# Performance work log

Hardware: AMD Instinct MI355X
Metric: run time of the kernel (lower is better)

The kernel has to match this reference:

```python
"""One inference step of a 2-layer YOCO-style hybrid decoder trunk (chunked spatial-gating MLP layer, then a sliding-window GQA layer with attention sinks reading a single shared K/V), run for a prompt group and a sample group with the same weights.

Inputs:
  x_prompt  (BATCH, SEQ, D_MODEL)          new sequences, positions 0..SEQ-1
  x_sample  (DEC_BATCH, DEC_SEQ, D_MODEL)  new tokens at positions PAST_LEN..PAST_LEN+DEC_SEQ-1
  cache_k   (DEC_BATCH, BUF_LEN, N_KV_HEADS, HEAD_DIM)  shared rotated keys of the last BUF_LEN=min(WINDOW,PAST_LEN) positions
  cache_v   (DEC_BATCH, BUF_LEN, N_KV_HEADS, HEAD_DIM)  shared values of the same positions
  weights (see setup_inputs)
Outputs (tuple):
  y_prompt        (BATCH, SEQ, D_MODEL)
  y_sample        (DEC_BATCH, DEC_SEQ, D_MODEL)
  new_k_prompt    (BATCH, min(WINDOW,SEQ), N_KV_HEADS, HEAD_DIM)        window buffer left by the prompt
  new_v_prompt    (BATCH, min(WINDOW,SEQ), N_KV_HEADS, HEAD_DIM)
  new_k_sample    (DEC_BATCH, min(WINDOW,PAST_LEN+DEC_SEQ), N_KV_HEADS, HEAD_DIM)  rolled window buffer
  new_v_sample    (DEC_BATCH, min(WINDOW,PAST_LEN+DEC_SEQ), N_KV_HEADS, HEAD_DIM)
  new_av_sample   (N_A_LAYERS, DEC_BATCH, DEC_SEQ, A_WIDTH)  normalised v rows of the new (partial) 128-chunk
"""
import jax, jax.numpy as jnp
from jax import lax

D_MODEL = 1024
BATCH = 8
SEQ = 2048
DEPTH = 2
DEC_BATCH = 128
DEC_SEQ = 1
PAST_LEN = 8192

N_A_LAYERS = DEPTH // 2
N_B_LAYERS = DEPTH - N_A_LAYERS
CHUNK = 128
A_WIDTH = 2 * D_MODEL
A_GROUPS = 8
A_GROUP_DIM = A_WIDTH // A_GROUPS
HEAD_DIM = 64
N_HEADS = D_MODEL // HEAD_DIM
N_KV_HEADS = 4
GQA_GROUP = N_HEADS // N_KV_HEADS
WINDOW = 128
Q_BLOCK = 128
ROT_DIM = HEAD_DIM // 4
ROPE_THETA = 500000.0
EPS = 1e-5
BUF_LEN = min(WINDOW, PAST_LEN)


def rms_norm(x, g):
    xf = x.astype(jnp.float32)
    y = xf * lax.rsqrt(jnp.mean(xf * xf, axis=-1, keepdims=True) + EPS)
    return (y * g.astype(jnp.float32)).astype(x.dtype)


def rotary(x, start):
    L = x.shape[1]
    pos = (start + jnp.arange(L)).astype(jnp.float32)
    inv = ROPE_THETA ** (-jnp.arange(0, ROT_DIM, 2, dtype=jnp.float32) / ROT_DIM)
    ang = pos[:, None] * inv[None, :]
    cos = jnp.cos(ang)[None, :, None, :]
    sin = jnp.sin(ang)[None, :, None, :]
    xr = x[..., :ROT_DIM].astype(jnp.float32)
    x1, x2 = xr[..., :ROT_DIM // 2], xr[..., ROT_DIM // 2:]
    rot = jnp.concatenate([x1 * cos - x2 * sin, x2 * cos + x1 * sin], axis=-1).astype(x.dtype)
    return jnp.concatenate([rot, x[..., ROT_DIM:]], axis=-1)


def chunk_gmlp_mixer(h, norm_g, w_in, v_norm_g, w_s, b_s, w_out):
    B, L, _ = h.shape
    xn = rms_norm(h, norm_g)
    proj = jnp.einsum('bld,de->ble', xn, w_in)
    u, v, gate = jnp.split(proj, 3, axis=-1)
    v = rms_norm(v, v_norm_g)
    cl = CHUNK if L >= CHUNK else L
    n = -(-L // cl)
    pad = n * cl - L
    vp = jnp.pad(v, ((0, 0), (0, pad), (0, 0))).reshape(B, n, cl, A_GROUPS, A_GROUP_DIM)
    causal = jnp.tril(jnp.ones((cl, cl), dtype=bool))
    ws = jnp.where(causal[None], w_s[:, :cl, :cl], 0)
    z = jnp.einsum('gij,bnjgc->bnigc', ws, vp) + b_s[:, :cl].T[None, None, :, :, None]
    z = z.reshape(B, n * cl, A_WIDTH)[:, :L]
    y = u * z * jax.nn.silu(gate)
    return jnp.einsum('ble,ed->bld', y, w_out), v


def shared_kv(h, kv_norm, w_kv, start):
    B, L, _ = h.shape
    xn = rms_norm(h, kv_norm)
    kv = jnp.einsum('bld,de->ble', xn, w_kv)
    k, v = jnp.split(kv, 2, axis=-1)
    k = rotary(k.reshape(B, L, N_KV_HEADS, HEAD_DIM), start)
    return k, v.reshape(B, L, N_KV_HEADS, HEAD_DIM)


def sliding_window_attention(q, k_ext, v_ext, sinks, start):
    B, L = q.shape[:2]
    qb = Q_BLOCK if L >= Q_BLOCK else L
    n = -(-L // qb)
    pad = n * qb - L
    q = jnp.pad(q, ((0, 0), (0, pad), (0, 0), (0, 0))).reshape(B, n, qb, N_KV_HEADS, GQA_GROUP, HEAD_DIM)
    k_ext = jnp.pad(k_ext, ((0, 0), (0, pad), (0, 0), (0, 0)))
    v_ext = jnp.pad(v_ext, ((0, 0), (0, pad), (0, 0), (0, 0)))
    span = WINDOW + qb
    idx = (jnp.arange(n) * qb)[:, None] + jnp.arange(span)[None, :]
    kb = k_ext[:, idx]
    vb = v_ext[:, idx]
    s = jnp.einsum('bnqkgd,bnskd->bnkgqs', q, kb, preferred_element_type=jnp.float32) * (HEAD_DIM ** -0.5)
    i = jnp.arange(qb)[:, None]
    j = jnp.arange(span)[None, :]
    band = (j >= i) & (j <= WINDOW + i)
    key_pos = start - WINDOW + idx
    valid = band[None] & (key_pos >= 0)[:, None, :]
    s = jnp.where(valid[None, :, None, None], s, -jnp.inf)
    sink = jnp.broadcast_to(sinks.astype(jnp.float32).reshape(1, 1, N_KV_HEADS, GQA_GROUP, 1, 1), s.shape[:-1] + (1,))
    p = jax.nn.softmax(jnp.concatenate([s, sink], axis=-1), axis=-1)[..., :-1]
    o = jnp.einsum('bnkgqs,bnskd->bnqkgd', p.astype(v_ext.dtype), vb)
    return o.reshape(B, n * qb, N_HEADS * HEAD_DIM)[:, :L]


def swa_mixer(h, k_ext, v_ext, start, norm_g, w_in, sinks, w_out):
    B, L, _ = h.shape
    xn = rms_norm(h, norm_g)
    proj = jnp.einsum('bld,de->ble', xn, w_in)
    q, gate = jnp.split(proj, 2, axis=-1)
    q = rotary(q.reshape(B, L, N_HEADS, HEAD_DIM), start)
    o = sliding_window_attention(q, k_ext, v_ext, sinks, start)
    return jnp.einsum('ble,ed->bld', o * jax.nn.silu(gate), w_out)


def trunk(x, start, k_past, v_past, norm_a, w_in_a, v_norm_a, w_s_a, b_s_a, w_out_a,
          kv_norm, w_kv, norm_b, w_in_b, sinks_b, w_out_b, final_norm):
    B, L, _ = x.shape
    front = WINDOW - k_past.shape[1]
    h = x
    a_rows = []
    k_ext = None
    v_ext = None
    for layer in range(DEPTH):
        if layer < N_A_LAYERS:
            out, v_rows = chunk_gmlp_mixer(h, norm_a[layer], w_in_a[layer], v_norm_a[layer],
                                           w_s_a[layer], b_s_a[layer], w_out_a[layer])
            h = h + out
            a_rows.append(v_rows)
        else:
            if layer == N_A_LAYERS:
                k_new, v_new = shared_kv(h, kv_norm, w_kv, start)
                k_ext = jnp.concatenate([jnp.pad(k_past, ((0, 0), (front, 0), (0, 0), (0, 0))).astype(k_new.dtype), k_new], axis=1)
                v_ext = jnp.concatenate([jnp.pad(v_past, ((0, 0), (front, 0), (0, 0), (0, 0))).astype(v_new.dtype), v_new], axis=1)
            lb = layer - N_A_LAYERS
            h = h + swa_mixer(h, k_ext, v_ext, start, norm_b[lb], w_in_b[lb], sinks_b[lb], w_out_b[lb])
    y = rms_norm(h, final_norm)
    keep = min(WINDOW, start + L)
    return y, k_ext[:, -keep:], v_ext[:, -keep:], jnp.stack(a_rows)


def setup_inputs(seed: int = 0) -> dict:
    key = jax.random.key(seed)
    ks = jax.random.split(key, 20)
    f32 = jnp.float32
    nrm = lambda k, shape, scale: jax.random.normal(k, shape, f32) * scale
    return {
        'x_prompt': nrm(ks[0], (BATCH, SEQ, D_MODEL), 1.0),
        'x_sample': nrm(ks[1], (DEC_BATCH, DEC_SEQ, D_MODEL), 1.0),
        'cache_k': nrm(ks[2], (DEC_BATCH, BUF_LEN, N_KV_HEADS, HEAD_DIM), 1.0),
        'cache_v': nrm(ks[3], (DEC_BATCH, BUF_LEN, N_KV_HEADS, HEAD_DIM), 1.0),
        'norm_a': 1.0 + nrm(ks[4], (N_A_LAYERS, D_MODEL), 0.1),
        'w_in_a': nrm(ks[5], (N_A_LAYERS, D_MODEL, 3 * A_WIDTH), D_MODEL ** -0.5),
        'v_norm_a': 1.0 + nrm(ks[6], (N_A_LAYERS, A_WIDTH), 0.1),
        'w_s_a': nrm(ks[7], (N_A_LAYERS, A_GROUPS, CHUNK, CHUNK), CHUNK ** -0.5),
        'b_s_a': 1.0 + nrm(ks[8], (N_A_LAYERS, A_GROUPS, CHUNK), 0.1),
        'w_out_a': nrm(ks[9], (N_A_LAYERS, A_WIDTH, D_MODEL), A_WIDTH ** -0.5),
        'kv_norm': 1.0 + nrm(ks[10], (D_MODEL,), 0.1),
        'w_kv': nrm(ks[11], (D_MODEL, 2 * N_KV_HEADS * HEAD_DIM), D_MODEL ** -0.5),
        'norm_b': 1.0 + nrm(ks[12], (N_B_LAYERS, D_MODEL), 0.1),
        'w_in_b': nrm(ks[13], (N_B_LAYERS, D_MODEL, 2 * N_HEADS * HEAD_DIM), D_MODEL ** -0.5),
        'sinks_b': nrm(ks[14], (N_B_LAYERS, N_HEADS), 1.0),
        'w_out_b': nrm(ks[15], (N_B_LAYERS, N_HEADS * HEAD_DIM, D_MODEL), (N_HEADS * HEAD_DIM) ** -0.5),
        'final_norm': 1.0 + nrm(ks[16], (D_MODEL,), 0.1),
    }


def reference(x_prompt, x_sample, cache_k, cache_v, norm_a, w_in_a, v_norm_a, w_s_a, b_s_a, w_out_a,
              kv_norm, w_kv, norm_b, w_in_b, sinks_b, w_out_b, final_norm):
    weights = (norm_a, w_in_a, v_norm_a, w_s_a, b_s_a, w_out_a, kv_norm, w_kv, norm_b, w_in_b, sinks_b, w_out_b, final_norm)
    empty = jnp.zeros((x_prompt.shape[0], 0, N_KV_HEADS, HEAD_DIM), x_prompt.dtype)
    y_prompt, new_k_prompt, new_v_prompt, _ = trunk(x_prompt, 0, empty, empty, *weights)
    y_sample, new_k_sample, new_v_sample, new_av_sample = trunk(x_sample, PAST_LEN, cache_k, cache_v, *weights)
    return (y_prompt, y_sample, new_k_prompt, new_v_prompt, new_k_sample, new_v_sample, new_av_sample)
```

## Files before the change

### kernel.hip

```cpp
#include <hip/hip_runtime.h>
#include <hip/hip_cooperative_groups.h>
#include <cstdio>
#include <cstdint>
namespace cg = cooperative_groups;
namespace pg8 {
#define PG8_LAS __attribute__((address_space(3)))
typedef unsigned short bf16_t;
typedef short bf16x8 __attribute__((ext_vector_type(8)));
typedef float f32x4 __attribute__((ext_vector_type(4)));
typedef unsigned u32x4 __attribute__((ext_vector_type(4)));
constexpr int BM = 256, BK = 64, HALF = 128, HTB = HALF * BK * 2  , STAGE_BYTES = 8 * HTB, NXCD = 8, WGM = 8;

__host__ __device__ __forceinline__ int lds_byte(int r, int c) { const int st = (r >> 4) * 2 + (c >> 5), rr = r & 15, cc = c & 31, ob = rr * 64 + cc * 2; return st * 1024 + (ob ^ (((ob >> 9) & 1) << 5)); }
__host__ __device__ __forceinline__ void stage_rc(int b, int& R, int& C) { const int st = b / 1024, sb = b % 1024, swz = sb ^ (((sb >> 9) & 1) << 5); R = (st >> 1) * 16 + swz / 64; C = (st & 1) * 32 + (swz % 64) / 2; }
__host__ __device__ __forceinline__ int perm32(int rho) { const int n = rho >> 4, i = rho & 15; return 8 * (i >> 2) + 4 * n + (i & 3); }

struct Unit { int pm, pn; };
struct Gemm { const bf16_t* A; const bf16_t* Bt; int M, N, K; };

struct StaticOrder {
    int nM, nN, nwg, G, c;
    __host__ __device__ void init(int M, int N, int G_, int c_) { nM = M / BM; nN = N / BM; nwg = nM * nN; G = G_; c = c_; }
    __host__ __device__ bool next(int i, Unit& u) const {
        const long L = (long)i * G + c; if (L >= nwg) return false;
// ... 213 lines not shown
                const float* wrow = w_s + ((size_t)g * 128 + i) * 128 + 8 * fq;
#pragma unroll
                for (int kk = 0; kk < 4; ++kk) {
                    if (kk <= kmax) {
                        const f32x4 w0 = *(const f32x4*)(wrow + 32 * kk), w1 = *(const f32x4*)(wrow + 32 * kk + 4);
                        const f32x4 q0 = *(const f32x4*)(qbase + 32 * kk), q1 = *(const f32x4*)(qbase + 32 * kk + 4);
                        const bf16x8 va0 = *(const bf16x8*)(vbase + 32 * kk), va1 = *(const bf16x8*)(vbase + (size_t)4 * TP + 32 * kk);
                        const int dj = i - (32 * kk + 8 * fq);
                        f32x4 t0, t1;
#pragma unroll
                        for (int e = 0; e < 4; ++e) {
                            const float a0 = w0[e] * rsqrtf(q0[e] * (1.0f / AW) + EPS), a1 = w1[e] * rsqrtf(q1[e] * (1.0f / AW) + EPS);
                            t0[e] = __int_as_float(__float_as_int(a0) & ~((dj - e) >> 31));
                            t1[e] = __int_as_float(__float_as_int(a1) & ~((dj - 4 - e) >> 31)); }
                        const bf16x8 bfv = __builtin_bit_cast(bf16x8, pack8(t0, t1));
                        z0 = __builtin_amdgcn_mfma_f32_16x16x32_bf16(va0, bfv, z0, 0, 0, 0);
                        z1 = __builtin_amdgcn_mfma_f32_16x16x32_bf16(va1, bfv, z1, 0, 0, 0);
                    }
                }
                const float bias = b_s[g * 128 + i];
                const f32x4 u0 = acc[ai][0][m][0], u1 = acc[ai][0][m][1], g0 = acc[ai][1][m][0], g1 = acc[ai][1][m][1];
                f32x4 y0, y1;
#pragma unroll
                for (int e = 0; e < 4; ++e) { y0[e] = u0[e] * (gv0[e] * z0[e] + bias) * silu(g0[e]); y1[e] = u1[e] * (gv1[e] * z1[e] + bias) * silu(g1[e]); }
                *(u32x4*)(Y + (size_t)(tok0 + i) * AW + chL) = pack8(y0, y1);
                asm volatile("" ::: "memory");
            }
        }
    }
};

template <bool WITH_BF16> struct EpiRes {
    static constexpr bool PERM = true, AFTER_DRAIN = false;
    const float* base; float* H; bf16_t* Hb; float* sq;
    __device__ __forceinline__ void operator()(const f32x4 (&acc)[2][2][4][2], const Unit& u, int wr_, int wc_, int fr_, int fq_) const {
        int fr = fr_, fq = fq_, wr = wr_, wc = wc_; asm volatile("" : "+v"(fr), "+v"(fq), "+s"(wr), "+s"(wc));
        const int col0 = u.pn * 256 + wc * 32 + 8 * fq;
#pragma unroll
        for (int ai = 0; ai < 2; ++ai)
#pragma unroll
            for (int m = 0; m < 4; ++m) {
                const int row = u.pm * 256 + ai * 128 + wr * 64 + m * 16 + fr; float s = 0.f;
#pragma unroll
                for (int bj = 0; bj < 2; ++bj) {
                    const size_t off = (size_t)row * DM + col0 + 128 * bj;
                    const f32x4 h0 = acc[ai][bj][m][0] + *(const f32x4*)(base + off), h1 = acc[ai][bj][m][1] + *(const f32x4*)(base + off + 4);
                    *(f32x4*)(H + off) = h0; *(f32x4*)(H + off + 4) = h1;
                    if (WITH_BF16) *(u32x4*)(Hb + off) = pack8(h0, h1);
#pragma unroll
                    for (int e = 0; e < 4; ++e) s += h0[e] * h0[e] + h1[e] * h1[e];
                }
                s += __shfl_xor(s, 16); s += __shfl_xor(s, 32);
                if (fq == 0) unsafeAtomicAdd(sq + row, s);
            }
    }
};

struct Epi3 {
    static constexpr bool PERM = true, AFTER_DRAIN = false;
    const float* hsq; const float* rope; bf16_t *Kb, *Vb, *Qb, *Gb; float *outk, *outv;
    __device__ __forceinline__ void operator()(const f32x4 (&acc)[2][2][4][2], const Unit& u, int wr_, int wc_, int fr_, int fq_) const {
        int fr = fr_, fq = fq_, wr = wr_, wc = wc_; asm volatile("" : "+v"(fr), "+v"(fq), "+s"(wr), "+s"(wc));
        const int pn = u.pn; const bool rot = (pn == 0 || (pn >= 2 && pn < 6)) && ((wc & 1) == 0);
#pragma unroll
        for (int ai = 0; ai < 2; ++ai)
#pragma unroll
            for (int m = 0; m < 4; ++m) {
                const int row = u.pm * 256 + ai * 128 + wr * 64 + m * 16 + fr, pos = row & 2047, b = row >> 11;
                const float rs = rsqrtf(hsq[row] * (1.0f / DM) + EPS);
                const float* rp = rope + pos * 16;
#pragma unroll
                for (int bj = 0; bj < 2; ++bj) {
                    f32x4 v0 = acc[ai][bj][m][0] * rs, v1 = acc[ai][bj][m][1] * rs;
                    const int cw = 128 * bj + 32 * wc + 8 * fq;
                    if (rot) {
                        const f32x4 c0 = *(const f32x4*)(rp), c1 = *(const f32x4*)(rp + 4), s0 = *(const f32x4*)(rp + 8), s1 = *(const f32x4*)(rp + 12);
#pragma unroll
                        for (int e = 0; e < 4; ++e) {
                            const float p0 = __shfl_xor(v0[e], 16), p1 = __shfl_xor(v1[e], 16);
                            const float a0 = fq == 0 ? v0[e] * c0[e] - p0 * s0[e] : v0[e] * c0[e] + p0 * s0[e];
                            const float a1 = fq == 0 ? v1[e] * c1[e] - p1 * s1[e] : v1[e] * c1[e] + p1 * s1[e];
                            if (fq < 2) { v0[e] = a0; v1[e] = a1; }
                        }
                    }
                    if (pn == 0) {
                        *(u32x4*)(Kb + (size_t)row * 256 + cw) = pack8(v0, v1);
                        if (pos >= 1920) { float* o = outk + ((size_t)(b * 128 + pos - 1920)) * 256 + cw; *(f32x4*)o = v0; *(f32x4*)(o + 4) = v1; }
                    } else if (pn == 1) {
                        *(u32x4*)(Vb + (size_t)row * 256 + cw) = pack8(v0, v1);
                        if (pos >= 1920) { float* o = outv + ((size_t)(b * 128 + pos - 1920)) * 256 + cw; *(f32x4*)o = v0; *(f32x4*)(o + 4) = v1; }
                    } else if (pn < 6) {
                        *(u32x4*)(Qb + (size_t)row * DM + 256 * (pn - 2) + cw) = pack8(v0 * 0.125f, v1 * 0.125f);
                    } else {
                        f32x4 g0, g1;
#pragma unroll
                        for (int e = 0; e < 4; ++e) { g0[e] = silu(v0[e]); g1[e] = silu(v1[e]); }
                        *(u32x4*)(Gb + (size_t)row * DM + 256 * (pn - 6) + cw) = pack8(g0, g1);
                    }
                }
            }
    }
};

template <class F> __device__ __forceinline__ void mini_gemm(const bf16_t* A, const bf16_t* Bt, int K, int N, int gw, int NGW, int lane, F epi) {
    const int fr = lane & 15, fq = lane >> 4, ntask = 8 * (N / 32);
    for (int task = gw; task < ntask; task += NGW) {
        const int rt = task & 7, ct = task >> 3;
        const bf16x8* ap = (const bf16x8*)(A + (size_t)(rt * 16 + fr) * K + 8 * fq);
        const bf16x8* b0 = (const bf16x8*)(Bt + (size_t)(ct * 32 + fr) * K + 8 * fq);
        const bf16x8* b1 = (const bf16x8*)(Bt + (size_t)(ct * 32 + 16 + fr) * K + 8 * fq);
        f32x4 c0 = {0.f, 0.f, 0.f, 0.f}, c1 = {0.f, 0.f, 0.f, 0.f};
#pragma unroll 8
        for (int kk = 0; kk < K / 32; ++kk) {
            const bf16x8 a = ap[kk * 4];
            c0 = __builtin_amdgcn_mfma_f32_16x16x32_bf16(b0[kk * 4], a, c0, 0, 0, 0);
            c1 = __builtin_amdgcn_mfma_f32_16x16x32_bf16(b1[kk * 4], a, c1, 0, 0, 0);
        }
        epi(rt * 16 + fr, ct * 32 + 4 * fq, c0); epi(rt * 16 + fr, ct * 32 + 16 + 4 * fq, c1);
    }
}

__device__ __forceinline__ void transpose_item(const float* W, int N, int K, const float* gain, bf16_t* dst, LAS float* scr, int k0, int n0, int lane) {
#pragma unroll 8
    for (int i = 0; i < 32; ++i) { const int kk = 2 * i + (lane >> 5); const float gk = gain ? gain[k0 + kk] : 1.0f; scr[kk * 33 + (lane & 31)] = W[(size_t)(k0 + kk) * N + n0 + (lane & 31)] * gk; }
    LDS_WAIT();
    const int c = lane & 7;
#pragma unroll
    for (int j = 0; j < 4; ++j) { const int n = (lane >> 3) + 8 * j; const LAS float* s = scr + (8 * c) * 33 + n;
        u32x4 o; o.x = pk2(s[0 * 33], s[1 * 33]); o.y = pk2(s[2 * 33], s[3 * 33]); o.z = pk2(s[4 * 33], s[5 * 33]); o.w = pk2(s[6 * 33], s[7 * 33]);
        *(u32x4*)(dst + (size_t)n * K + k0 + 8 * c) = o; }
    LDS_WAIT();
}
__device__ __forceinline__ float rope_inv(int i) {
    return i == 0 ? 1.0f : i == 1 ? 0.19392274474868576f : i == 2 ? 0.03760603093086393f : i == 3 ? 0.007292664737217109f : i == 4 ? 0.001414213562373095f :
           i == 5 ? 0.0002742481756762073f : i == 6 ? 5.318295896944988e-05f : 1.031338537721246e-05f;
}

__device__ __forceinline__ void prologue(ArgP P, LAS unsigned char* lds, int gw, int NGW, int wave, int lane) {
    unsigned char* ws = P->ws;
    LAS float* scr = (LAS float*)(lds + wave * 8704);
    bf16_t* W1t = (bf16_t*)(ws + WS_W1); bf16_t* W2t = (bf16_t*)(ws + WS_W2); bf16_t* W3t = (bf16_t*)(ws + WS_W3); bf16_t* W4t = (bf16_t*)(ws + WS_W4);
    constexpr int I1 = 16 * 192, I2 = 32 * 32, I3 = 16 * 16, I4 = 16 * 64, I5 = 16 * 32;
    for (int it = gw; it < I1 + I2 + I3 + I4 + I5; it += NGW) {
        int r = it;
        if (r < I1) { const int kb = r / 192, nb = r % 192, n0 = 32 * nb, ty = n0 >> 11, ch = n0 & 2047;
            const int drow = ty == 1 ? ch : 2048 + (ch >> 7) * 256 + (ch & 127) + (ty == 2 ? 128 : 0);
            transpose_item(P->w_in_a, 6144, 1024, P->norm_a, W1t + (size_t)drow * 1024, scr, 64 * kb, n0, lane); continue; }
        r -= I1;
        if (r < I2) { const int kb = r / 32, nb = r % 32; transpose_item(P->w_out_a, 1024, 2048, nullptr, W2t + (size_t)(32 * nb) * 2048, scr, 64 * kb, 32 * nb, lane); continue; }
        r -= I2;
        if (r < I3) { const int kb = r / 16, nb = r % 16; transpose_item(P->w_kv, 512, 1024, P->kv_norm, W3t + (size_t)(32 * nb) * 1024, scr, 64 * kb, 32 * nb, lane); continue; }
        r -= I3;
        if (r < I4) { const int kb = r / 64, nb = r % 64; transpose_item(P->w_in_b, 2048, 1024, P->norm_b, W3t + (size_t)(512 + 32 * nb) * 1024, scr, 64 * kb, 32 * nb, lane); continue; }
        r -= I4;
        { const int kb = r / 32, nb = r % 32; transpose_item(P->w_out_b, 1024, 1024, nullptr, W4t + (size_t)(32 * nb) * 1024, scr, 64 * kb, 32 * nb, lane); }
    }
    bf16_t* XN = (bf16_t*)(ws + WS_XN);
    for (int row = gw; row < TT; row += NGW) {
        const float* xr = row < TP ? P->x_prompt + (size_t)row * DM : P->x_sample + (size_t)(row - TP) * DM;
        f32x4 v[4]; float s = 0.f;
#pragma unroll
        for (int j = 0; j < 4; ++j) { v[j] = *(const f32x4*)(xr + 4 * lane + 256 * j); s += (v[j][0] * v[j][0] + v[j][1] * v[j][1]) + (v[j][2] * v[j][2] + v[j][3] * v[j][3]); }
        const float rs = rsqrtf(wave_sum(s) * (1.0f / DM) + EPS);
#pragma unroll
        for (int j = 0; j < 4; ++j) { u32x2 o; o.x = pk2(v[j][0] * rs, v[j][1] * rs); o.y = pk2(v[j][2] * rs, v[j][3] * rs); *(u32x2*)(XN + (size_t)row * DM + 4 * lane + 256 * j) = o; }
    }
    const int gt = gw * 64 + lane, NGT = NGW * 64;
    float* small = (float*)(ws + WS_SMALL);
    for (int i = gt; i < 3 * 32768; i += NGT) small[i] = 0.f;
// ... 102 lines not shown
        const float* rp = rope + 2048 * 16;
        const float cs = rp[lane & 7], sn = rp[8 + (lane & 7)];
        float q[4];
#pragma unroll
        for (int hq = 0; hq < 4; ++hq) {
            float x = rowp[512 + (4 * kvh + hq) * 64 + lane]; const float pr = __shfl_xor(x, 8);
            if (lane < 8) x = x * cs - pr * sn; else if (lane < 16) x = x * cs + pr * sn;
            q[hq] = x * 0.125f;
        }
        float kn = rowp[kvh * 64 + lane]; { const float pr = __shfl_xor(kn, 8); if (lane < 8) kn = kn * cs - pr * sn; else if (lane < 16) kn = kn * cs + pr * sn; }
        const float vn = rowp[256 + kvh * 64 + lane];
        out[OUT_KS + ((size_t)(b * 128 + 127)) * 256 + kvh * 64 + lane] = kn;
        out[OUT_VS + ((size_t)(b * 128 + 127)) * 256 + kvh * 64 + lane] = vn;
        const float* k0p = cache_k + ((size_t)(b * 128 + lane)) * 256 + kvh * 64;
        const float* k1p = k0p + 64 * 256;
        float s0[4] = {0.f, 0.f, 0.f, 0.f}, s1[4] = {0.f, 0.f, 0.f, 0.f};
#pragma unroll
        for (int d4 = 0; d4 < 16; ++d4) {
            const f32x4 ka = *(const f32x4*)(k0p + 4 * d4), kb = *(const f32x4*)(k1p + 4 * d4);
#pragma unroll
            for (int c = 0; c < 4; ++c)
#pragma unroll
                for (int hq = 0; hq < 4; ++hq) { const float qd = __int_as_float(__builtin_amdgcn_readlane(__float_as_int(q[hq]), 4 * d4 + c)); s0[hq] += qd * ka[c]; s1[hq] += qd * kb[c]; }
        }
        float o[4];
#pragma unroll
        for (int hq = 0; hq < 4; ++hq) {
            const float snew = wave_sum(q[hq] * kn), sink = sinks_b[4 * kvh + hq];
            const float mx = fmaxf(fmaxf(wave_max(fmaxf(s0[hq], s1[hq])), snew), sink);
            const float p0 = __expf(s0[hq] - mx), p1 = __expf(s1[hq] - mx), pn = __expf(snew - mx);
            const float den = wave_sum(p0 + p1) + pn + __expf(sink - mx);
            s0[hq] = p0 / den; s1[hq] = p1 / den; o[hq] = (pn / den) * vn;
        }
        const float* vp = cache_v + ((size_t)(b * 128)) * 256 + kvh * 64 + lane;
#pragma unroll 8
        for (int key = 0; key < 64; ++key) {
            const float va = vp[(size_t)key * 256], vb = vp[(size_t)(key + 64) * 256];
#pragma unroll
            for (int hq = 0; hq < 4; ++hq) {
                o[hq] += __int_as_float(__builtin_amdgcn_readlane(__float_as_int(s0[hq]), key)) * va;
                o[hq] += __int_as_float(__builtin_amdgcn_readlane(__float_as_int(s1[hq]), key)) * vb;
            }
        }
#pragma unroll
        for (int hq = 0; hq < 4; ++hq) {
            const int col = (4 * kvh + hq) * 64 + lane;
            const float gt = silu(rowp[1536 + col]);
            const unsigned w = pk2(o[hq] * gt, 0.f);
            OG[(size_t)(TP + b) * DM + col] = (bf16_t)(w & 0xffffu);
        }
    }
}

__device__ __forceinline__ ArgP args_ptr() { ArgP p = (ArgP)__builtin_amdgcn_kernarg_segment_ptr(); asm volatile("" : "+s"(p)); return p; }
#define WSP(T, off) ((T*)(ws + (off)))
#define SMALLF(i) (WSP(float, WS_SMALL) + (i) * 32768)

__global__ void __launch_bounds__(512, 2) yoco_fwd(Params Pin) {
    extern __shared__ __attribute__((aligned(16))) unsigned char lds_raw[];
    LAS unsigned char* lds = (LAS unsigned char*)lds_raw;
    cg::grid_group grid = cg::this_grid();
    const int tid = threadIdx.x, lane = tid & 63, wave = __builtin_amdgcn_readfirstlane(tid >> 6);
    const int G = gridDim.x, bid = blockIdx.x, gw = bid * NWV + wave, NGW = G * NWV;

    { ArgP A = args_ptr(); prologue(A, lds, gw, NGW, wave, lane); }
    grid.sync();

    {
        ArgP A = args_ptr(); unsigned char* ws = A->ws;
        pg8::Gemm g{WSP(bf16_t, WS_W1), WSP(bf16_t, WS_XN), AW, TP, DM}; pg8::StaticOrder S; S.init(AW, TP, G, bid);
        EpiVT E{WSP(bf16_t, WS_VT), SMALLF(0)};
        pg8::gemm_phase<EpiVT, pg8::StaticOrder, true, true>(lds, g, S, E);
    }
    {
        ArgP A = args_ptr(); unsigned char* ws = A->ws; float* UVGS = WSP(float, WS_UVGS);
        mini_gemm(WSP(bf16_t, WS_XN) + (size_t)TP * DM, WSP(bf16_t, WS_W1), DM, 6144, gw, NGW, lane, [=](int row, int n, f32x4 v) {
            int ty, ch; if (n < 2048) { ty = 1; ch = n; } else { const int t = (n - 2048) >> 8, w = (n - 2048) & 255; if (w < 128) { ty = 0; ch = 128 * t + w; } else { ty = 2; ch = 128 * t + w - 128; } }
            *(f32x4*)(UVGS + ((size_t)row * 3 + ty) * AW + ch) = v; });
    }
    grid.sync();

    {
        ArgP A = args_ptr(); unsigned char* ws = A->ws;
        pg8::Gemm g{WSP(bf16_t, WS_XN), WSP(bf16_t, WS_W1) + (size_t)2048 * DM, TP, 4096, DM}; pg8::StaticOrder S; S.init(TP, 4096, G, bid);
        EpiUG E{WSP(bf16_t, WS_VT), SMALLF(0), A->w_s_a, A->b_s_a, A->v_norm_a, WSP(bf16_t, WS_Y)};
        pg8::gemm_phase<EpiUG, pg8::StaticOrder, true, true>(lds, g, S, E);
    }
    {
        ArgP A = args_ptr(); unsigned char* ws = A->ws; const float* UVGS = WSP(float, WS_UVGS); bf16_t* Y = WSP(bf16_t, WS_Y);
        const float* v_norm = A->v_norm_a; const float* w_s = A->w_s_a; const float* b_s = A->b_s_a; float* out = A->out;
        for (int b = gw; b < TS; b += NGW) {
            const float* ur = UVGS + (size_t)b * 3 * AW; const float* vr = ur + AW; const float* gr = ur + 2 * AW;
            f32x4 vv[8]; float s = 0.f;
#pragma unroll
            for (int i = 0; i < 8; ++i) { vv[i] = *(const f32x4*)(vr + 4 * (lane + 64 * i)); s += (vv[i][0] * vv[i][0] + vv[i][1] * vv[i][1]) + (vv[i][2] * vv[i][2] + vv[i][3] * vv[i][3]); }
            const float rs = rsqrtf(wave_sum(s) * (1.0f / AW) + EPS);
#pragma unroll
            for (int i = 0; i < 8; ++i) {
                const int c = 4 * (lane + 64 * i), gi = c >> 8;
                const f32x4 gvv = *(const f32x4*)(v_norm + c), uu = *(const f32x4*)(ur + c), gg = *(const f32x4*)(gr + c);
                const float w00 = w_s[(size_t)gi * 128 * 128], b0 = b_s[gi * 128];
                f32x4 vn, y;
#pragma unroll
                for (int e = 0; e < 4; ++e) { vn[e] = vv[i][e] * rs * gvv[e]; y[e] = uu[e] * (w00 * vn[e] + b0) * silu(gg[e]); }
                *(f32x4*)(out + OUT_AV + (size_t)b * AW + c) = vn;
                u32x2 o; o.x = pk2(y[0], y[1]); o.y = pk2(y[2], y[3]);
                *(u32x2*)(Y + (size_t)(TP + b) * AW + c) = o;
            }
        }
    }
    grid.sync();

    {
        ArgP A = args_ptr(); unsigned char* ws = A->ws;
        pg8::Gemm g{WSP(bf16_t, WS_Y), WSP(bf16_t, WS_W2), TP, DM, AW}; pg8::StaticOrder S; S.init(TP, DM, G, bid);
        EpiRes<true> E{A->x_prompt, A->out, WSP(bf16_t, WS_XN), SMALLF(1)};
        pg8::gemm_phase<EpiRes<true>, pg8::StaticOrder, true, true>(lds, g, S, E);
    }
    {
        ArgP A = args_ptr(); unsigned char* ws = A->ws; const float* xs = A->x_sample; float* H = A->out; bf16_t* H1b = WSP(bf16_t, WS_XN); float* hsq = SMALLF(1);
        mini_gemm(WSP(bf16_t, WS_Y) + (size_t)TP * AW, WSP(bf16_t, WS_W2), AW, DM, gw, NGW, lane, [=](int row, int n, f32x4 v) {
            const f32x4 h = v + *(const f32x4*)(xs + (size_t)row * DM + n);
            *(f32x4*)(H + (size_t)(TP + row) * DM + n) = h;
            u32x2 o; o.x = pk2(h[0], h[1]); o.y = pk2(h[2], h[3]); *(u32x2*)(H1b + (size_t)(TP + row) * DM + n) = o;
            float s = (h[0] * h[0] + h[1] * h[1]) + (h[2] * h[2] + h[3] * h[3]); s += __shfl_xor(s, 16); s += __shfl_xor(s, 32);
            if ((threadIdx.x & 63) < 16) unsafeAtomicAdd(hsq + TP + row, s); });
    }
    grid.sync();

    {
        ArgP A = args_ptr(); unsigned char* ws = A->ws; float* out = A->out;
        pg8::Gemm g{WSP(bf16_t, WS_XN), WSP(bf16_t, WS_W3), TP, 2560, DM}; pg8::StaticOrder S; S.init(TP, 2560, G, bid);
        Epi3 E{SMALLF(1), SMALLF(3), WSP(bf16_t, WS_Y), WSP(bf16_t, WS_Y) + (size_t)TP * 256, WSP(bf16_t, WS_VT), WSP(bf16_t, WS_VT) + (size_t)TP * DM, out + OUT_KP, out + OUT_VP};
        pg8::gemm_phase<Epi3, pg8::StaticOrder, true, true>(lds, g, S, E);
    }
    {
        ArgP A = args_ptr(); unsigned char* ws = A->ws; float* KVQGS = WSP(float, WS_KVQGS); const float* hsq = SMALLF(1);
        mini_gemm(WSP(bf16_t, WS_XN) + (size_t)TP * DM, WSP(bf16_t, WS_W3), DM, 2560, gw, NGW, lane, [=](int row, int n, f32x4 v) {
            const float rs = rsqrtf(hsq[TP + row] * (1.0f / DM) + EPS);
            *(f32x4*)(KVQGS + (size_t)row * 2560 + n) = v * rs; });
    }
    grid.sync();

    {
        ArgP A = args_ptr(); unsigned char* ws = A->ws;
        attn_prompt(lds, WSP(bf16_t, WS_VT), WSP(bf16_t, WS_Y), WSP(bf16_t, WS_Y) + (size_t)TP * 256, WSP(bf16_t, WS_VT) + (size_t)TP * DM, A->sinks_b, WSP(bf16_t, WS_XN), G, bid, tid, wave, lane);
    }
    {
        ArgP A = args_ptr(); unsigned char* ws = A->ws;
        attn_sample(A->cache_k, A->cache_v, A->sinks_b, A->out, WSP(float, WS_KVQGS), SMALLF(3), WSP(bf16_t, WS_XN), gw, NGW, lane);
    }
    grid.sync();

    {
        ArgP A = args_ptr(); unsigned char* ws = A->ws; float* H = A->out;
        pg8::Gemm g{WSP(bf16_t, WS_XN), WSP(bf16_t, WS_W4), TP, DM, DM}; pg8::StaticOrder S; S.init(TP, DM, G, bid);
        EpiRes<false> E{H, H, nullptr, SMALLF(2)};
        pg8::gemm_phase<EpiRes<false>, pg8::StaticOrder, true, true>(lds, g, S, E);
    }
    {
        ArgP A = args_ptr(); unsigned char* ws = A->ws; float* H = A->out; float* h2sq = SMALLF(2);
        mini_gemm(WSP(bf16_t, WS_XN) + (size_t)TP * DM, WSP(bf16_t, WS_W4), DM, DM, gw, NGW, lane, [=](int row, int n, f32x4 v) {
            float* hp = H + (size_t)(TP + row) * DM + n;
            const f32x4 h = v + *(const f32x4*)hp; *(f32x4*)hp = h;
            float s = (h[0] * h[0] + h[1] * h[1]) + (h[2] * h[2] + h[3] * h[3]); s += __shfl_xor(s, 16); s += __shfl_xor(s, 32);
            if ((threadIdx.x & 63) < 16) unsafeAtomicAdd(h2sq + TP + row, s); });
    }
    grid.sync();

    {
        ArgP A = args_ptr(); unsigned char* ws = A->ws; float* H = A->out; const float* h2sq = SMALLF(2); const float* fnp = A->final_norm;
        for (int row = gw; row < TT; row += NGW) {
            const float rs = rsqrtf(h2sq[row] * (1.0f / DM) + EPS);
            float* hp = H + (size_t)row * DM;
#pragma unroll
            for (int j = 0; j < 4; ++j) { const int c = 4 * lane + 256 * j; const f32x4 h = *(const f32x4*)(hp + c), fn = *(const f32x4*)(fnp + c); *(f32x4*)(hp + c) = h * rs * fn; }
        }
    }
}

extern "C" void kernel_launch(void* const* d_in, const int* in_sizes, int n_in, void* d_out, int out_size, void* d_ws, size_t ws_size, hipStream_t stream) {
    constexpr int LDS_BYTES = pg8::STAGE_BYTES;
    static int grid_blocks = 0;
    if (grid_blocks == 0) {
        if (n_in != 17 || ws_size < WS_END) { fprintf(stderr, "kernel_launch: unexpected inputs (n_in %d, ws %zu)\n", n_in, ws_size); grid_blocks = -1; return; }
        int dev = 0, cus = 0, per_cu = 0;
        hipGetDevice(&dev); hipDeviceGetAttribute(&cus, hipDeviceAttributeMultiprocessorCount, dev);
        if (hipFuncSetAttribute((const void*)yoco_fwd, hipFuncAttributeMaxDynamicSharedMemorySize, LDS_BYTES) != hipSuccess) { fprintf(stderr, "kernel_launch: hipFuncSetAttribute failed\n"); grid_blocks = -1; return; }
        if (hipOccupancyMaxActiveBlocksPerMultiprocessor(&per_cu, (const void*)yoco_fwd, 512, LDS_BYTES) != hipSuccess || per_cu < 1) { fprintf(stderr, "kernel_launch: occupancy query says %d blocks per CU\n", per_cu); per_cu = 1; }
        (void)hipGetLastError();
        grid_blocks = cus;
    }
    if (grid_blocks < 0) return;
    Params p{};
    p.x_prompt = (const float*)d_in[0]; p.x_sample = (const float*)d_in[1]; p.cache_k = (const float*)d_in[2]; p.cache_v = (const float*)d_in[3];
    p.norm_a = (const float*)d_in[4]; p.w_in_a = (const float*)d_in[5]; p.v_norm_a = (const float*)d_in[6]; p.w_s_a = (const float*)d_in[7]; p.b_s_a = (const float*)d_in[8];
    p.w_out_a = (const float*)d_in[9]; p.kv_norm = (const float*)d_in[10]; p.w_kv = (const float*)d_in[11]; p.norm_b = (const float*)d_in[12]; p.w_in_b = (const float*)d_in[13];
    p.sinks_b = (const float*)d_in[14]; p.w_out_b = (const float*)d_in[15]; p.final_norm = (const float*)d_in[16];
    p.out = (float*)d_out; p.ws = (unsigned char*)d_ws;
    void* args[] = {&p};
    hipError_t e = hipLaunchCooperativeKernel((const void*)yoco_fwd, dim3(grid_blocks), dim3(512), args, LDS_BYTES, stream);
    if (e != hipSuccess) fprintf(stderr, "kernel_launch: cooperative launch failed: %s (grid %d)\n", hipGetErrorString(e), grid_blocks);
}
```

Measured before the change: 1.039 ms.

## Replace grid.sync with hierarchical per-XCD barrier and batch mini_gemm loads

Replaces cooperative-groups grid syncs with a custom two-level barrier: blocks first count arrivals per XCD, then one leader per XCD joins a top-level counter, with spin timeouts. The barrier words are zeroed by a memset before each launch. The mini_gemm K loop now loads eight A/B fragments before issuing the MFMAs, with sched_barriers to keep more loads in flight. It also adds repetition macros and null epilogues for timing phases, plus compiler memory fences in the epilogues. The hand-rolled barrier adds a risk of hangs or memory-ordering errors, and the extra memset adds work on the host side.

```diff
diff --git a/kernel.hip b/kernel.hip
--- a/kernel.hip
+++ b/kernel.hip
@@ -289,6 +289,7 @@
                 }
                 s += __shfl_xor(s, 16); s += __shfl_xor(s, 32);
                 if (fq == 0) unsafeAtomicAdd(sq + row, s);
+                if (m & 1) asm volatile("" ::: "memory");
             }
     }
 };
@@ -335,10 +336,28 @@
                         *(u32x4*)(Gb + (size_t)row * DM + 256 * (pn - 6) + cw) = pack8(g0, g1);
                     }
                 }
+                asm volatile("" ::: "memory");
             }
     }
 };
 
+
+struct EpiNull {
+    static constexpr bool PERM = true, AFTER_DRAIN = false;
+    float* dummy;
+    __device__ __forceinline__ void operator()(const f32x4 (&acc)[2][2][4][2], const Unit& u, int wr, int wc, int fr, int fq) const {
+        float s = 0.f;
+#pragma unroll
+        for (int ai = 0; ai < 2; ++ai)
+#pragma unroll
+            for (int bj = 0; bj < 2; ++bj)
+#pragma unroll
+                for (int m = 0; m < 4; ++m)
+#pragma unroll
+                    for (int n = 0; n < 2; ++n) s += (acc[ai][bj][m][n][0] + acc[ai][bj][m][n][1]) + (acc[ai][bj][m][n][2] + acc[ai][bj][m][n][3]);
+        if (s == 123456.789f) dummy[u.pm * 64 + u.pn + wr + wc + fr + fq] = s;
+    }
+};
 template <class F> __device__ __forceinline__ void mini_gemm(const bf16_t* A, const bf16_t* Bt, int K, int N, int gw, int NGW, int lane, F epi) {
     const int fr = lane & 15, fq = lane >> 4, ntask = 8 * (N / 32);
     for (int task = gw; task < ntask; task += NGW) {
@@ -347,11 +366,17 @@
         const bf16x8* b0 = (const bf16x8*)(Bt + (size_t)(ct * 32 + fr) * K + 8 * fq);
         const bf16x8* b1 = (const bf16x8*)(Bt + (size_t)(ct * 32 + 16 + fr) * K + 8 * fq);
         f32x4 c0 = {0.f, 0.f, 0.f, 0.f}, c1 = {0.f, 0.f, 0.f, 0.f};
-#pragma unroll 8
-        for (int kk = 0; kk < K / 32; ++kk) {
-            const bf16x8 a = ap[kk * 4];
-            c0 = __builtin_amdgcn_mfma_f32_16x16x32_bf16(b0[kk * 4], a, c0, 0, 0, 0);
-            c1 = __builtin_amdgcn_mfma_f32_16x16x32_bf16(b1[kk * 4], a, c1, 0, 0, 0);
+        for (int kb = 0; kb < K / 32; kb += 8) {
+            bf16x8 a[8], x0[8], x1[8];
+#pragma unroll
+            for (int i = 0; i < 8; ++i) { a[i] = ap[(kb + i) * 4]; x0[i] = b0[(kb + i) * 4]; x1[i] = b1[(kb + i) * 4]; }
+            __builtin_amdgcn_sched_barrier(0);
+#pragma unroll
+            for (int i = 0; i < 8; ++i) {
+                c0 = __builtin_amdgcn_mfma_f32_16x16x32_bf16(x0[i], a[i], c0, 0, 0, 0);
+                c1 = __builtin_amdgcn_mfma_f32_16x16x32_bf16(x1[i], a[i], c1, 0, 0, 0);
+            }
+            __builtin_amdgcn_sched_barrier(0);
         }
         epi(rt * 16 + fr, ct * 32 + 4 * fq, c0); epi(rt * 16 + fr, ct * 32 + 16 + 4 * fq, c1);
     }
@@ -560,6 +585,92 @@
     }
 }
 
+
+#ifndef REP0
+#define REP0 1
+#endif
+#ifndef REP1
+#define REP1 1
+#endif
+#ifndef REP2
+#define REP2 1
+#endif
+#ifndef REP3
+#define REP3 1
+#endif
+#ifndef REP4
+#define REP4 1
+#endif
+#ifndef REP5
+#define REP5 1
+#endif
+#ifndef REP6
+#define REP6 1
+#endif
+#ifndef REP7
+#define REP7 1
+#endif
+#ifndef REPS
+#define REPS 1
+#endif
+#define GSYNC() do { for (int r_ = 0; r_ < REPS; ++r_) { ArgP A_ = args_ptr(); xcd_barrier((unsigned*)(A_->ws + WS_SMALL) + BAR_F32_IDX, bst); } } while (0)
+constexpr size_t WS_DUMMY = WS_END;
+
+#define XB_TMO      128
+#define XB_XCNT(j)  (256  + 64 * (j))
+#define XB_XSUB(j)  (1280 + 64 * (j))
+#define XB_XGEN(j)  (2304 + 64 * (j))
+#define XB_TOP      3328
+#define XB_TOPGEN   3392
+#define XCD_BAR_WORDS 3456
+#define XB_SPIN_CAP (1u << 18)
+__device__ __forceinline__ unsigned xb_ld(unsigned* p)              { return __hip_atomic_load(p, __ATOMIC_RELAXED, __HIP_MEMORY_SCOPE_AGENT); }
+__device__ __forceinline__ unsigned xb_add(unsigned* p, unsigned v) { return __hip_atomic_fetch_add(p, v, __ATOMIC_RELAXED, __HIP_MEMORY_SCOPE_AGENT); }
+__device__ __forceinline__ unsigned xb_xcc_id() { return (unsigned)__builtin_amdgcn_s_getreg((3 << 11) | 20) & 0xFu; }
+#define XB_SPIN(cond, bar) do { unsigned _sp = 0; while (cond) { __builtin_amdgcn_s_sleep(1); \
+    if ((++_sp & 255u) == 0u) { if (xb_ld(&(bar)[XB_TMO])) break; if (_sp > XB_SPIN_CAP) { atomicAdd(&(bar)[XB_TMO], 1u); break; } } } } while (0)
+__device__ __forceinline__ void xcd_barrier_complete(unsigned* bar, unsigned x, unsigned& nloc, unsigned& nx) {
+    const unsigned G = gridDim.x * gridDim.y * gridDim.z;
+    unsigned sum, cnt, mine, sp = 0u;
+    for (;;) {
+        sum = 0u; cnt = 0u; mine = 0u;
+#pragma unroll
+        for (unsigned j = 0; j < 16; ++j) { const unsigned c = xb_ld(&bar[XB_XCNT(j)]); sum += c; cnt += (c > 0u) ? 1u : 0u; mine = (j == x) ? c : mine; }
+        if (sum == G) break;
+        __builtin_amdgcn_s_sleep(1);
+        if ((++sp & 255u) == 0u) { if (xb_ld(&bar[XB_TMO])) break; if (sp > XB_SPIN_CAP) { atomicAdd(&bar[XB_TMO], 1u); break; } }
+    }
+    nloc = mine > 0u ? mine : 1u; nx = cnt > 0u ? cnt : 1u;
+}
+__device__ __forceinline__ void xcd_barrier(unsigned* bar, volatile LAS unsigned* st) {
+    asm volatile("s_waitcnt vmcnt(0)" ::: "memory");
+    __syncthreads();
+    if (threadIdx.x == 0) {
+        const unsigned x = xb_xcc_id();
+        __builtin_amdgcn_s_waitcnt(0);
+        unsigned nloc = st[0], nx = st[1];
+        if (nloc == 0u) { xcd_barrier_complete(bar, x, nloc, nx); st[0] = nloc; st[1] = nx; }
+        const unsigned old = xb_add(&bar[XB_XSUB(x)], 1u);
+        const unsigned gen = old / nloc;
+        if (old + 1u == (gen + 1u) * nloc) {
+            __builtin_amdgcn_fence(__ATOMIC_RELEASE, "agent");
+            asm volatile("s_waitcnt vmcnt(0)" ::: "memory");
+            const unsigned og = xb_add(&bar[XB_TOP], 1u);
+            const unsigned tg = og / nx;
+            if (og + 1u == (tg + 1u) * nx) xb_add(&bar[XB_TOPGEN], 1u);
+            else XB_SPIN(xb_ld(&bar[XB_TOPGEN]) == tg, bar);
+            __builtin_amdgcn_fence(__ATOMIC_ACQUIRE, "agent");
+            xb_add(&bar[XB_XGEN(x)], 1u);
+            asm volatile("s_waitcnt vmcnt(0)" ::: "memory");
+        } else {
+            XB_SPIN(xb_ld(&bar[XB_XGEN(x)]) == gen, bar);
+            __builtin_amdgcn_fence(__ATOMIC_ACQUIRE, "agent");
+            asm volatile("s_waitcnt vmcnt(0)" ::: "memory");
+        }
+    }
+    __syncthreads();
+}
+constexpr int BAR_F32_IDX = 200704;
 __device__ __forceinline__ ArgP args_ptr() { ArgP p = (ArgP)__builtin_amdgcn_kernarg_segment_ptr(); asm volatile("" : "+s"(p)); return p; }
 #define WSP(T, off) ((T*)(ws + (off)))
 #define SMALLF(i) (WSP(float, WS_SMALL) + (i) * 32768)
@@ -568,34 +679,56 @@
     extern __shared__ __attribute__((aligned(16))) unsigned char lds_raw[];
     LAS unsigned char* lds = (LAS unsigned char*)lds_raw;
     cg::grid_group grid = cg::this_grid();
-    const int tid = threadIdx.x, lane = tid & 63, wave = __builtin_amdgcn_readfirstlane(tid >> 6);
+    const int tid0 = threadIdx.x, wave = __builtin_amdgcn_readfirstlane(tid0 >> 6);
+#define PH_IDS int tid = tid0; asm volatile("" : "+v"(tid)); const int lane = tid & 63; (void)lane
     const int G = gridDim.x, bid = blockIdx.x, gw = bid * NWV + wave, NGW = G * NWV;
-
-    { ArgP A = args_ptr(); prologue(A, lds, gw, NGW, wave, lane); }
-    grid.sync();
-
-    {
-        ArgP A = args_ptr(); unsigned char* ws = A->ws;
+    volatile LAS unsigned* bst = (volatile LAS unsigned*)(lds + pg8::STAGE_BYTES);
+    { ArgP A_ = args_ptr(); unsigned char* ws_ = A_->ws; unsigned* bar = (unsigned*)(ws_ + WS_SMALL) + BAR_F32_IDX;
+      if (ws_ == nullptr) grid.sync();
+      if (tid0 == 0) { bst[0] = 0u; bst[1] = 0u; (void)xb_add(&bar[XB_XCNT(xb_xcc_id())], 1u); } }
+    __syncthreads();
+
+    for (int rep = 0; rep < REP0; ++rep) { PH_IDS; ArgP A = args_ptr(); prologue(A, lds, gw, NGW, wave, lane); }
+    GSYNC();
+
+    for (int rep = 0; rep < REP1; ++rep) {
+        PH_IDS; ArgP A = args_ptr(); unsigned char* ws = A->ws;
         pg8::Gemm g{WSP(bf16_t, WS_W1), WSP(bf16_t, WS_XN), AW, TP, DM}; pg8::StaticOrder S; S.init(AW, TP, G, bid);
-        EpiVT E{WSP(bf16_t, WS_VT), SMALLF(0)};
+        EpiVT E{WSP(bf16_t, WS_VT), rep == 0 ? SMALLF(0) : SMALLF(5)};
         pg8::gemm_phase<EpiVT, pg8::StaticOrder, true, true>(lds, g, S, E);
     }
-    {
-        ArgP A = args_ptr(); unsigned char* ws = A->ws; float* UVGS = WSP(float, WS_UVGS);
+    for (int rep = 0; rep < REP1; ++rep) {
+        PH_IDS; ArgP A = args_ptr(); unsigned char* ws = A->ws; float* UVGS = WSP(float, WS_UVGS);
         mini_gemm(WSP(bf16_t, WS_XN) + (size_t)TP * DM, WSP(bf16_t, WS_W1), DM, 6144, gw, NGW, lane, [=](int row, int n, f32x4 v) {
             int ty, ch; if (n < 2048) { ty = 1; ch = n; } else { const int t = (n - 2048) >> 8, w = (n - 2048) & 255; if (w < 128) { ty = 0; ch = 128 * t + w; } else { ty = 2; ch = 128 * t + w - 128; } }
             *(f32x4*)(UVGS + ((size_t)row * 3 + ty) * AW + ch) = v; });
     }
-    grid.sync();
-
-    {
-        ArgP A = args_ptr(); unsigned char* ws = A->ws;
+
+#ifdef XK
+    for (int rep = 0; rep < XK; ++rep) {
+        PH_IDS; ArgP A = args_ptr(); unsigned char* ws = A->ws;
+        pg8::Gemm g{WSP(bf16_t, WS_W1), WSP(bf16_t, WS_XN), AW, TP, DM}; pg8::StaticOrder S; S.init(AW, TP, G, bid);
+        EpiNull E{WSP(float, WS_DUMMY)};
+        pg8::gemm_phase<EpiNull, pg8::StaticOrder, true, true>(lds, g, S, E);
+    }
+#endif
+#ifdef XM
+    for (int rep = 0; rep < XM; ++rep) {
+        PH_IDS; ArgP A = args_ptr(); unsigned char* ws = A->ws; float* DUM = WSP(float, WS_DUMMY);
+        mini_gemm(WSP(bf16_t, WS_XN) + (size_t)TP * DM, WSP(bf16_t, WS_W1), DM, 6144, gw, NGW, lane, [=](int row, int n, f32x4 v) {
+            *(f32x4*)(DUM + ((size_t)row * 6144) + n) = v; });
+    }
+#endif
+    GSYNC();
+
+    for (int rep = 0; rep < REP2; ++rep) {
+        PH_IDS; ArgP A = args_ptr(); unsigned char* ws = A->ws;
         pg8::Gemm g{WSP(bf16_t, WS_XN), WSP(bf16_t, WS_W1) + (size_t)2048 * DM, TP, 4096, DM}; pg8::StaticOrder S; S.init(TP, 4096, G, bid);
         EpiUG E{WSP(bf16_t, WS_VT), SMALLF(0), A->w_s_a, A->b_s_a, A->v_norm_a, WSP(bf16_t, WS_Y)};
         pg8::gemm_phase<EpiUG, pg8::StaticOrder, true, true>(lds, g, S, E);
     }
     {
-        ArgP A = args_ptr(); unsigned char* ws = A->ws; const float* UVGS = WSP(float, WS_UVGS); bf16_t* Y = WSP(bf16_t, WS_Y);
+        PH_IDS; ArgP A = args_ptr(); unsigned char* ws = A->ws; const float* UVGS = WSP(float, WS_UVGS); bf16_t* Y = WSP(bf16_t, WS_Y);
         const float* v_norm = A->v_norm_a; const float* w_s = A->w_s_a; const float* b_s = A->b_s_a; float* out = A->out;
         for (int b = gw; b < TS; b += NGW) {
             const float* ur = UVGS + (size_t)b * 3 * AW; const float* vr = ur + AW; const float* gr = ur + 2 * AW;
@@ -617,16 +750,16 @@
             }
         }
     }
-    grid.sync();
-
-    {
-        ArgP A = args_ptr(); unsigned char* ws = A->ws;
+    GSYNC();
+
+    for (int rep = 0; rep < REP3; ++rep) {
+        PH_IDS; ArgP A = args_ptr(); unsigned char* ws = A->ws;
         pg8::Gemm g{WSP(bf16_t, WS_Y), WSP(bf16_t, WS_W2), TP, DM, AW}; pg8::StaticOrder S; S.init(TP, DM, G, bid);
-        EpiRes<true> E{A->x_prompt, A->out, WSP(bf16_t, WS_XN), SMALLF(1)};
+        EpiRes<true> E{A->x_prompt, A->out, WSP(bf16_t, WS_XN), rep == 0 ? SMALLF(1) : SMALLF(5)};
         pg8::gemm_phase<EpiRes<true>, pg8::StaticOrder, true, true>(lds, g, S, E);
     }
-    {
-        ArgP A = args_ptr(); unsigned char* ws = A->ws; const float* xs = A->x_sample; float* H = A->out; bf16_t* H1b = WSP(bf16_t, WS_XN); float* hsq = SMALLF(1);
+    for (int rep = 0; rep < REP3; ++rep) {
+        PH_IDS; ArgP A = args_ptr(); unsigned char* ws = A->ws; const float* xs = A->x_sample; float* H = A->out; bf16_t* H1b = WSP(bf16_t, WS_XN); float* hsq = rep == 0 ? SMALLF(1) : SMALLF(5);
         mini_gemm(WSP(bf16_t, WS_Y) + (size_t)TP * AW, WSP(bf16_t, WS_W2), AW, DM, gw, NGW, lane, [=](int row, int n, f32x4 v) {
             const f32x4 h = v + *(const f32x4*)(xs + (size_t)row * DM + n);
             *(f32x4*)(H + (size_t)(TP + row) * DM + n) = h;
@@ -634,61 +767,61 @@
             float s = (h[0] * h[0] + h[1] * h[1]) + (h[2] * h[2] + h[3] * h[3]); s += __shfl_xor(s, 16); s += __shfl_xor(s, 32);
             if ((threadIdx.x & 63) < 16) unsafeAtomicAdd(hsq + TP + row, s); });
     }
-    grid.sync();
-
-    {
-        ArgP A = args_ptr(); unsigned char* ws = A->ws; float* out = A->out;
+    GSYNC();
+
+    for (int rep = 0; rep < REP4; ++rep) {
+        PH_IDS; ArgP A = args_ptr(); unsigned char* ws = A->ws; float* out = A->out;
         pg8::Gemm g{WSP(bf16_t, WS_XN), WSP(bf16_t, WS_W3), TP, 2560, DM}; pg8::StaticOrder S; S.init(TP, 2560, G, bid);
         Epi3 E{SMALLF(1), SMALLF(3), WSP(bf16_t, WS_Y), WSP(bf16_t, WS_Y) + (size_t)TP * 256, WSP(bf16_t, WS_VT), WSP(bf16_t, WS_VT) + (size_t)TP * DM, out + OUT_KP, out + OUT_VP};
         pg8::gemm_phase<Epi3, pg8::StaticOrder, true, true>(lds, g, S, E);
     }
-    {
-        ArgP A = args_ptr(); unsigned char* ws = A->ws; float* KVQGS = WSP(float, WS_KVQGS); const float* hsq = SMALLF(1);
+    for (int rep = 0; rep < REP4; ++rep) {
+        PH_IDS; ArgP A = args_ptr(); unsigned char* ws = A->ws; float* KVQGS = WSP(float, WS_KVQGS); const float* hsq = SMALLF(1);
         mini_gemm(WSP(bf16_t, WS_XN) + (size_t)TP * DM, WSP(bf16_t, WS_W3), DM, 2560, gw, NGW, lane, [=](int row, int n, f32x4 v) {
             const float rs = rsqrtf(hsq[TP + row] * (1.0f / DM) + EPS);
             *(f32x4*)(KVQGS + (size_t)row * 2560 + n) = v * rs; });
     }
-    grid.sync();
-
+    GSYNC();
+
+    for (int rep = 0; rep < REP5; ++rep) {
+        PH_IDS; ArgP A = args_ptr(); unsigned char* ws = A->ws;
+        attn_prompt(lds, WSP(bf16_t, WS_VT), WSP(bf16_t, WS_Y), WSP(bf16_t, WS_Y) + (size_t)TP * 256, WSP(bf16_t, WS_VT) + (size_t)TP * DM, A->sinks_b, WSP(bf16_t, WS_XN), G, bid, tid, wave, lane);
+    }
+    for (int rep = 0; rep < REP5; ++rep) {
+        PH_IDS; ArgP A = args_ptr(); unsigned char* ws = A->ws;
+        attn_sample(A->cache_k, A->cache_v, A->sinks_b, A->out, WSP(float, WS_KVQGS), SMALLF(3), WSP(bf16_t, WS_XN), gw, NGW, lane);
+    }
+    GSYNC();
+
+    for (int rep = REP6 - 1; rep >= 0; --rep) {
+        PH_IDS; ArgP A = args_ptr(); unsigned char* ws = A->ws; float* H = A->out;
+        pg8::Gemm g{WSP(bf16_t, WS_XN), WSP(bf16_t, WS_W4), TP, DM, DM}; pg8::StaticOrder S; S.init(TP, DM, G, bid);
+        EpiRes<false> E{H, rep == 0 ? H : WSP(float, WS_DUMMY), nullptr, rep == 0 ? SMALLF(2) : SMALLF(5)};
+        pg8::gemm_phase<EpiRes<false>, pg8::StaticOrder, true, true>(lds, g, S, E);
+    }
     {
-        ArgP A = args_ptr(); unsigned char* ws = A->ws;
-        attn_prompt(lds, WSP(bf16_t, WS_VT), WSP(bf16_t, WS_Y), WSP(bf16_t, WS_Y) + (size_t)TP * 256, WSP(bf16_t, WS_VT) + (size_t)TP * DM, A->sinks_b, WSP(bf16_t, WS_XN), G, bid, tid, wave, lane);
-    }
-    {
-        ArgP A = args_ptr(); unsigned char* ws = A->ws;
-        attn_sample(A->cache_k, A->cache_v, A->sinks_b, A->out, WSP(float, WS_KVQGS), SMALLF(3), WSP(bf16_t, WS_XN), gw, NGW, lane);
-    }
-    grid.sync();
-
-    {
-        ArgP A = args_ptr(); unsigned char* ws = A->ws; float* H = A->out;
-        pg8::Gemm g{WSP(bf16_t, WS_XN), WSP(bf16_t, WS_W4), TP, DM, DM}; pg8::StaticOrder S; S.init(TP, DM, G, bid);
-        EpiRes<false> E{H, H, nullptr, SMALLF(2)};
-        pg8::gemm_phase<EpiRes<false>, pg8::StaticOrder, true, true>(lds, g, S, E);
-    }
-    {
-        ArgP A = args_ptr(); unsigned char* ws = A->ws; float* H = A->out; float* h2sq = SMALLF(2);
+        PH_IDS; ArgP A = args_ptr(); unsigned char* ws = A->ws; float* H = A->out; float* h2sq = SMALLF(2);
         mini_gemm(WSP(bf16_t, WS_XN) + (size_t)TP * DM, WSP(bf16_t, WS_W4), DM, DM, gw, NGW, lane, [=](int row, int n, f32x4 v) {
             float* hp = H + (size_t)(TP + row) * DM + n;
             const f32x4 h = v + *(const f32x4*)hp; *(f32x4*)hp = h;
             float s = (h[0] * h[0] + h[1] * h[1]) + (h[2] * h[2] + h[3] * h[3]); s += __shfl_xor(s, 16); s += __shfl_xor(s, 32);
             if ((threadIdx.x & 63) < 16) unsafeAtomicAdd(h2sq + TP + row, s); });
     }
-    grid.sync();
-
-    {
-        ArgP A = args_ptr(); unsigned char* ws = A->ws; float* H = A->out; const float* h2sq = SMALLF(2); const float* fnp = A->final_norm;
+    GSYNC();
+
+    for (int rep = REP7 - 1; rep >= 0; --rep) {
+        PH_IDS; ArgP A = args_ptr(); unsigned char* ws = A->ws; float* H = A->out; const float* h2sq = SMALLF(2); const float* fnp = A->final_norm; float* HO = rep == 0 ? H : WSP(float, WS_DUMMY);
         for (int row = gw; row < TT; row += NGW) {
             const float rs = rsqrtf(h2sq[row] * (1.0f / DM) + EPS);
-            float* hp = H + (size_t)row * DM;
-#pragma unroll
-            for (int j = 0; j < 4; ++j) { const int c = 4 * lane + 256 * j; const f32x4 h = *(const f32x4*)(hp + c), fn = *(const f32x4*)(fnp + c); *(f32x4*)(hp + c) = h * rs * fn; }
+            const float* hp = H + (size_t)row * DM; float* ho = HO + (size_t)row * DM;
+#pragma unroll
+            for (int j = 0; j < 4; ++j) { const int c = 4 * lane + 256 * j; const f32x4 h = *(const f32x4*)(hp + c), fn = *(const f32x4*)(fnp + c); *(f32x4*)(ho + c) = h * rs * fn; }
         }
     }
 }
 
 extern "C" void kernel_launch(void* const* d_in, const int* in_sizes, int n_in, void* d_out, int out_size, void* d_ws, size_t ws_size, hipStream_t stream) {
-    constexpr int LDS_BYTES = pg8::STAGE_BYTES;
+    constexpr int LDS_BYTES = pg8::STAGE_BYTES + 16;
     static int grid_blocks = 0;
     if (grid_blocks == 0) {
         if (n_in != 17 || ws_size < WS_END) { fprintf(stderr, "kernel_launch: unexpected inputs (n_in %d, ws %zu)\n", n_in, ws_size); grid_blocks = -1; return; }
@@ -706,6 +839,7 @@
     p.w_out_a = (const float*)d_in[9]; p.kv_norm = (const float*)d_in[10]; p.w_kv = (const float*)d_in[11]; p.norm_b = (const float*)d_in[12]; p.w_in_b = (const float*)d_in[13];
     p.sinks_b = (const float*)d_in[14]; p.w_out_b = (const float*)d_in[15]; p.final_norm = (const float*)d_in[16];
     p.out = (float*)d_out; p.ws = (unsigned char*)d_ws;
+    if (hipMemsetAsync((unsigned char*)d_ws + WS_SMALL + (size_t)BAR_F32_IDX * 4, 0, XCD_BAR_WORDS * 4, stream) != hipSuccess) { fprintf(stderr, "kernel_launch: memset of the barrier words failed\n"); return; }
     void* args[] = {&p};
     hipError_t e = hipLaunchCooperativeKernel((const void*)yoco_fwd, dim3(grid_blocks), dim3(512), args, LDS_BYTES, stream);
     if (e != hipSuccess) fprintf(stderr, "kernel_launch: cooperative launch failed: %s (grid %d)\n", hipGetErrorString(e), grid_blocks);
```

New measurement: 883.4 us. 15.0% less time.
